# Performance work log

Measured on AMD Instinct MI355X. Metric: run time of the kernel, lower is better.

Reference implementation:

```python
import math
import jax, jax.numpy as jnp
from jax import lax

D_MODEL = 2048
BATCH = 8
SEQ = 2048
DEPTH = 2

N_EVEN = (DEPTH + 1) // 2
N_ODD = DEPTH // 2
MIX_HALF = D_MODEL // 2
Q_BLOCK = 128
MAX_POS_OFFSET = 1024
RMS_EPS = 1e-6

MLA_NOPE = 128
MLA_ROPE = 64
MLA_V = 128
MLA_HEADS = MIX_HALF // MLA_V
MLA_Q_RANK = D_MODEL // 4
MLA_KV_RANK = D_MODEL // 4
ROPE_THETA = 10000.0

GLA_HEADS = 4
GLA_DK = MIX_HALF // 2 // GLA_HEADS
GLA_DV = MIX_HALF // GLA_HEADS
GLA_GATE_RANK = 16
GLA_GATE_NORM = 16.0
GLA_CHUNK = 64

S5_WIDTH = MIX_HALF
S5_GROUP = 16
S5_GROUPS = S5_WIDTH // S5_GROUP
S5_STATE = 64
S5_DT_MIN = 0.001
S5_DT_MAX = 0.1

DIFF_DQK = 64
DIFF_DV = 2 * DIFF_DQK
DIFF_HEADS = MIX_HALF // DIFF_DV

FFN_HIDDEN = -(-8 * D_MODEL // (3 * 256)) * 256

EVEN_SIZES = (MLA_Q_RANK, MLA_KV_RANK, MLA_ROPE,
              GLA_HEADS * GLA_DK, GLA_HEADS * GLA_DK, GLA_HEADS * GLA_DV,
              GLA_GATE_RANK, GLA_HEADS * GLA_DV)
EVEN_COLS = (MLA_Q_RANK + MLA_KV_RANK + MLA_ROPE + 2 * GLA_HEADS * GLA_DK
             + 2 * GLA_HEADS * GLA_DV + GLA_GATE_RANK)
ODD_SIZES = (S5_WIDTH, DIFF_HEADS * 2 * DIFF_DQK, DIFF_HEADS * 2 * DIFF_DQK, DIFF_HEADS * DIFF_DV)
ODD_COLS = S5_WIDTH + 4 * DIFF_HEADS * DIFF_DQK + DIFF_HEADS * DIFF_DV


def rms_norm(x, g):
    xf = x.astype(jnp.float32)
    y = xf * lax.rsqrt(jnp.mean(xf * xf, axis=-1, keepdims=True) + RMS_EPS)
    return y.astype(x.dtype) * g


def split_cols(t, sizes):
    idx, acc = [], 0
    for s in sizes[:-1]:
        acc += s
        idx.append(acc)
    return jnp.split(t, idx, axis=-1)


def apply_rope(t, pos):
    half = t.shape[-1] // 2
    inv_freq = ROPE_THETA ** (-jnp.arange(half, dtype=jnp.float32) / half)
    ang = pos.astype(jnp.float32)[..., None] * inv_freq
    ang = ang.reshape(ang.shape[:2] + (1,) * (t.ndim - 3) + (half,))
    cos, sin = jnp.cos(ang), jnp.sin(ang)
    tf = t.astype(jnp.float32)
    t1, t2 = tf[..., :half], tf[..., half:]
    return jnp.concatenate([t1 * cos - t2 * sin, t2 * cos + t1 * sin], axis=-1).astype(t.dtype)


def to_blocks(t):
    b, s = t.shape[:2]
    return jnp.moveaxis(t.reshape((b, s // Q_BLOCK, Q_BLOCK) + t.shape[2:]), 1, 0)


def from_blocks(t):
    nb, b = t.shape[:2]
    return jnp.moveaxis(t, 0, 1).reshape((b, nb * t.shape[2]) + t.shape[3:])


def alibi_slopes(n_heads):
    return jnp.exp2(-8.0 * jnp.arange(1, n_heads + 1, dtype=jnp.float32) / n_heads)


def mla_attention(q_nope, q_rope, k_nope, k_rope, v):
    s_len = q_nope.shape[1]
    scale = (MLA_NOPE + MLA_ROPE) ** -0.5
    k_idx = jnp.arange(s_len)

    def block(args):
        qn, qr, start = args
        s = (jnp.einsum('bqhd,bkhd->bhqk', qn, k_nope)
             + jnp.einsum('bqhd,bkd->bhqk', qr, k_rope)).astype(jnp.float32) * scale
        mask = k_idx[None, :] <= (start + jnp.arange(Q_BLOCK))[:, None]
        p = jax.nn.softmax(jnp.where(mask, s, -jnp.inf), axis=-1).astype(v.dtype)
        return jnp.einsum('bhqk,bkhd->bqhd', p, v)

    starts = jnp.arange(s_len // Q_BLOCK, dtype=jnp.int32) * Q_BLOCK
    out = lax.map(block, (to_blocks(q_nope), to_blocks(q_rope), starts))
    return from_blocks(out)


def gla_chunked(q, k, v, log_a):
    b, s_len, h, dk = q.shape
    dv = v.shape[-1]
    nc = s_len // GLA_CHUNK

    def chunks(t):
        return t.reshape(b, nc, GLA_CHUNK, h, t.shape[-1]).transpose(1, 0, 3, 2, 4)

    causal = jnp.tril(jnp.ones((GLA_CHUNK, GLA_CHUNK), dtype=bool))[None, None, :, :, None]

    def step(state, inp):
        qc, kc, vc, gc = inp
        cum = jnp.cumsum(gc, axis=2)
        o_inter = jnp.einsum('bhid,bhde->bhie', qc * jnp.exp(cum), state)
        rel = cum[:, :, :, None, :] - cum[:, :, None, :, :]
        decay = jnp.exp(jnp.where(causal, rel, -jnp.inf))
        attn = jnp.einsum('bhid,bhjd,bhijd->bhij', qc, kc, decay)
        o_intra = jnp.einsum('bhij,bhje->bhie', attn, vc)
        last = cum[:, :, -1:, :]
        new_state = (jnp.exp(last[:, :, 0, :])[..., None] * state
                     + jnp.einsum('bhjd,bhje->bhde', kc * jnp.exp(last - cum), vc))
        return new_state, o_inter + o_intra

    state0 = jnp.zeros((b, h, dk, dv), jnp.float32)
    _, out = lax.scan(step, state0, (chunks(q), chunks(k), chunks(v), chunks(log_a)))
    return out.transpose(1, 0, 3, 2, 4).reshape(b, s_len, h, dv)


def _complex_affine_combine(e1, e2):
    a1r, a1i, b1r, b1i = e1
    a2r, a2i, b2r, b2i = e2
    return (a2r * a1r - a2i * a1i, a2r * a1i + a2i * a1r,
            a2r * b1r - a2i * b1i + b2r, a2r * b1i + a2i * b1r + b2i)


def s5_mixer(u, a_re, a_im, log_dt, b_re, b_im, c_re, c_im, d_skip, w_glu, b_glu):
    f32 = jnp.float32
    bsz, s_len, _ = u.shape
    uf = u.astype(f32).reshape(bsz, s_len, S5_GROUPS, S5_GROUP)
    dt = jnp.exp(log_dt.astype(f32))[:, None]
    lr, li = a_re.astype(f32), a_im.astype(f32)
    mag = jnp.exp(lr * dt)
    abar_r, abar_i = mag * jnp.cos(li * dt), mag * jnp.sin(li * dt)
    den = lr * lr + li * li
    zr, zi = abar_r - 1.0, abar_i
    fr = (zr * lr + zi * li) / den
    fi = (zi * lr - zr * li) / den
    br, bi = b_re.astype(f32), b_im.astype(f32)
    bbar_r = fr[..., None] * br - fi[..., None] * bi
    bbar_i = fr[..., None] * bi + fi[..., None] * br
    bu_r = jnp.einsum('gnp,bsgp->bsgn', bbar_r, uf)
    bu_i = jnp.einsum('gnp,bsgp->bsgn', bbar_i, uf)
    a_r = jnp.broadcast_to(abar_r, (1, s_len, S5_GROUPS, S5_STATE))
    a_i = jnp.broadcast_to(abar_i, (1, s_len, S5_GROUPS, S5_STATE))
    _, _, x_r, x_i = lax.associative_scan(_complex_affine_combine, (a_r, a_i, bu_r, bu_i), axis=1)
    y = (jnp.einsum('gpn,bsgn->bsgp', c_re.astype(f32), x_r)
         - jnp.einsum('gpn,bsgn->bsgp', c_im.astype(f32), x_i)
         + d_skip.astype(f32) * uf).reshape(bsz, s_len, S5_WIDTH)
    z = jax.nn.gelu(y)
    out = z * jax.nn.sigmoid(z @ w_glu.astype(f32) + b_glu.astype(f32))
    return out.astype(u.dtype)


def diff_attention(q, k, v, pos, lam, slopes):
    s_len = q.shape[1]
    scale = DIFF_DQK ** -0.5
    k_idx = jnp.arange(s_len)

    def block(args):
        qb, pb, start = args
        s = jnp.einsum('bqhcd,bkhcd->bhcqk', qb, k).astype(jnp.float32) * scale
        dist = jnp.abs(pb[:, :, None] - pos[:, None, :]).astype(jnp.float32)
        s = s - slopes[None, :, None, None, None] * dist[:, None, None]
        mask = k_idx[None, :] <= (start + jnp.arange(Q_BLOCK))[:, None]
        p = jax.nn.softmax(jnp.where(mask, s, -jnp.inf), axis=-1)
        attn = (p[:, :, 0] - lam * p[:, :, 1]).astype(v.dtype)
        return jnp.einsum('bhqk,bkhd->bqhd', attn, v)

    starts = jnp.arange(s_len // Q_BLOCK, dtype=jnp.int32) * Q_BLOCK
    out = lax.map(block, (to_blocks(q), to_blocks(pos), starts))
    return from_blocks(out)


def mla_gla_mixer(hn, pos, w_in, q_norm, w_uq, kv_norm, w_ukv, w_gate_up, b_gate, g_norm, w_out):
    bsz, s_len, _ = hn.shape
    c_q, c_kv, k_rope, g_q, g_k, g_v, g_lr, g_out = split_cols(hn @ w_in, EVEN_SIZES)
    q = (rms_norm(c_q, q_norm) @ w_uq).reshape(bsz, s_len, MLA_HEADS, MLA_NOPE + MLA_ROPE)
    q_nope, q_rope = q[..., :MLA_NOPE], apply_rope(q[..., MLA_NOPE:], pos)
    kv = (rms_norm(c_kv, kv_norm) @ w_ukv).reshape(bsz, s_len, MLA_HEADS, MLA_NOPE + MLA_V)
    k_nope, v = kv[..., :MLA_NOPE], kv[..., MLA_NOPE:]
    o_mla = mla_attention(q_nope, q_rope, k_nope, apply_rope(k_rope, pos), v)
    o_mla = o_mla.reshape(bsz, s_len, MLA_HEADS * MLA_V)
    f32 = jnp.float32
    gq = g_q.reshape(bsz, s_len, GLA_HEADS, GLA_DK).astype(f32) * GLA_DK ** -0.5
    gk = g_k.reshape(bsz, s_len, GLA_HEADS, GLA_DK).astype(f32)
    gv = g_v.reshape(bsz, s_len, GLA_HEADS, GLA_DV).astype(f32)
    log_a = jax.nn.log_sigmoid((g_lr @ w_gate_up + b_gate).astype(f32)) / GLA_GATE_NORM
    log_a = log_a.reshape(bsz, s_len, GLA_HEADS, GLA_DK)
    o = rms_norm(gla_chunked(gq, gk, gv, log_a).astype(hn.dtype), g_norm)
    o_gla = o.reshape(bsz, s_len, GLA_HEADS * GLA_DV) * jax.nn.silu(g_out)
    return jnp.concatenate([o_mla, o_gla], axis=-1) @ w_out


def s5_diff_mixer(hn, pos, slopes, lambda_init, w_in, a_re, a_im, log_dt, b_re, b_im, c_re, c_im,
                  d_skip, w_glu, b_glu, lq1, lk1, lq2, lk2, d_norm, w_out):
    bsz, s_len, _ = hn.shape
    u, dq, dk, dv = split_cols(hn @ w_in, ODD_SIZES)
    o_s5 = s5_mixer(u, a_re, a_im, log_dt, b_re, b_im, c_re, c_im, d_skip, w_glu, b_glu)
    f32 = jnp.float32
    lam = (jnp.exp(jnp.sum(lq1.astype(f32) * lk1.astype(f32)))
           - jnp.exp(jnp.sum(lq2.astype(f32) * lk2.astype(f32))) + lambda_init)
    q = dq.reshape(bsz, s_len, DIFF_HEADS, 2, DIFF_DQK)
    k = dk.reshape(bsz, s_len, DIFF_HEADS, 2, DIFF_DQK)
    v = dv.reshape(bsz, s_len, DIFF_HEADS, DIFF_DV)
    o = rms_norm(diff_attention(q, k, v, pos, lam, slopes), d_norm) * (1.0 - lambda_init)
    o_diff = o.reshape(bsz, s_len, DIFF_HEADS * DIFF_DV)
    return jnp.concatenate([o_s5, o_diff], axis=-1) @ w_out


def swiglu(h, w_gate, w_up, w_down):
    return (jax.nn.silu(h @ w_gate) * (h @ w_up)) @ w_down


def setup_inputs(seed: int = 0) -> dict:
    key = jax.random.key(seed)
    keys = jax.random.split(key, 48)
    counter = [0]
    f32 = jnp.float32

    def nk():
        counter[0] += 1
        return keys[counter[0] - 1]

    def nrm(shape, fan_in):
        return jax.random.normal(nk(), shape, f32) * fan_in ** -0.5

    def gain(shape):
        return 1.0 + 0.02 * jax.random.normal(nk(), shape, f32)

    def small(shape, s):
        return s * jax.random.normal(nk(), shape, f32)

    x = jax.random.normal(nk(), (BATCH, SEQ, D_MODEL), f32)
    positions = (jax.random.randint(nk(), (BATCH, 1), 0, MAX_POS_OFFSET, dtype=jnp.int32)
# ... rest of the reference not shown
```

## Files before the change

kernel.hip:

```cpp
#include <hip/hip_runtime.h>
#include <hip/hip_cooperative_groups.h>
#include <cstdio>
#include <cstdint>
#include <cmath>
namespace cg = cooperative_groups;

#define DI __device__ __forceinline__
#define LAS __attribute__((address_space(3)))
typedef unsigned short bf16_t;
typedef short bf16x8 __attribute__((ext_vector_type(8)));
typedef short s16x4 __attribute__((ext_vector_type(4)));
typedef float f32x4 __attribute__((ext_vector_type(4)));
typedef float f32x2 __attribute__((ext_vector_type(2)));
typedef float f32x16 __attribute__((ext_vector_type(16)));
typedef unsigned u32x4 __attribute__((ext_vector_type(4)));
typedef unsigned u32x2 __attribute__((ext_vector_type(2)));
typedef int i32x4 __attribute__((ext_vector_type(4)));
typedef __bf16 bf16x2_t __attribute__((ext_vector_type(2)));

#define MFMA32(a, b, c) __builtin_amdgcn_mfma_f32_32x32x16_bf16((a), (b), (c), 0, 0, 0)
#define MFMA16(a, b, c) __builtin_amdgcn_mfma_f32_16x16x32_bf16((a), (b), (c), 0, 0, 0)
#define LDS_WAIT() asm volatile("s_waitcnt lgkmcnt(0)" ::: "memory")

DI unsigned pk2(float lo, float hi) { f32x2 v = {lo, hi}; bf16x2_t b = __builtin_convertvector(v, bf16x2_t); return __builtin_bit_cast(unsigned, b); }
// ... 49 lines not shown
constexpr size_t WS_ACT = WS_PROJ;
static_assert(WS_ACT + (size_t)NTOK * FFH * 2 <= WS_END, "ACT overlay");
static_assert(WS_END <= (size_t)512 * 1024 * 1024, "workspace");

constexpr int LDS_RING = 131072, MISC_OFF = LDS_RING, LDS_BYTES = LDS_RING + 1024;

namespace pg8 {
constexpr int BM = 256, BK = 64, HALF = 128, HTB = HALF * BK * 2, NXCD = 8, WGM = 4;
DI int lds_byte(int r, int c) { const int st = (r >> 4) * 2 + (c >> 5), rr = r & 15, cc = c & 31, ob = rr * 64 + cc * 2; return st * 1024 + (ob ^ (((ob >> 9) & 1) << 5)); }
DI void stage_rc(int b, int& R, int& C) { const int st = b / 1024, sb = b % 1024, swz = sb ^ (((sb >> 9) & 1) << 5); R = (st >> 1) * 16 + swz / 64; C = (st & 1) * 32 + (swz % 64) / 2; }
DI int perm32(int rho) { const int n = rho >> 4, i = rho & 15; return 8 * (i >> 2) + 4 * n + (i & 3); }

struct Unit { int pm, pn; };
struct Gemm { const bf16_t* A; const bf16_t* Bt; int M, N, K, lda; };

struct StaticOrder {
    int nM, nN, nwg, G, c;
    DI void init(int M, int N, int G_, int c_) { nM = M / BM; nN = N / BM; nwg = nM * nN; G = G_; c = c_; }
    DI bool next(int i, Unit& u) const {
        const long L = (long)i * G + c; if (L >= nwg) return false;
        int wgid = (int)L; { const int q = nwg / NXCD, r = nwg % NXCD, xcd = wgid % NXCD, off = wgid / NXCD; wgid = (xcd < r ? xcd * (q + 1) : r * (q + 1) + (xcd - r) * q) + off; }
        const int nig = WGM * nN, gid = wgid / nig, fm = gid * WGM, gsz = (nM - fm) < WGM ? (nM - fm) : WGM;
        u.pm = fm + ((wgid % nig) % gsz); u.pn = (wgid % nig) / gsz; return true;
    }
};


struct EpiBf16 {
    static constexpr bool PERM = true;
    bf16_t* O; int ldc; int split_pn; bf16_t* O2; int ld2; const float* ss;
    DI void operator()(const f32x4 (&acc)[2][2][4][2], const Unit& u, int wr, int wc, int fr, int fq) const {
        const int row0 = u.pm * BM + wr * 64 + fr;
        const bool sp = u.pn >= split_pn;
        bf16_t* base = sp ? O2 : O; const int ld = sp ? ld2 : ldc;
        const int col0 = (sp ? 0 : u.pn * BM) + wc * 32 + 8 * fq;
        float rsv[8];
#pragma unroll
        for (int q = 0; q < 8; ++q) rsv[q] = ss ? ss[row0 + (q >> 2) * HALF + (q & 3) * 16] : 0.f;
#pragma unroll
        for (int q = 0; q < 8; ++q) rsv[q] = ss ? 1.f / sqrtf(rsv[q] * (1.f / DM) + RMS_EPS) : 1.f;
#pragma unroll
        for (int ai = 0; ai < 2; ++ai)
#pragma unroll
            for (int m = 0; m < 4; ++m) { const int row = row0 + ai * HALF + m * 16; bf16_t* rowp = base + (size_t)row * ld + col0;
                const float rs = rsv[ai * 4 + m];
#pragma unroll
                for (int bj = 0; bj < 2; ++bj) { if (sp && bj == 1) continue;
                    const f32x4 v0 = acc[ai][bj][m][0] * rs, v1 = acc[ai][bj][m][1] * rs;
                    u32x4 w; w.x = pk2(v0[0], v0[1]); w.y = pk2(v0[2], v0[3]); w.z = pk2(v1[0], v1[1]); w.w = pk2(v1[2], v1[3]);
                    *(u32x4*)(rowp + bj * HALF) = w; } }
    }
};
struct EpiNone { static constexpr bool PERM = true; DI void operator()(const f32x4 (&acc)[2][2][4][2], const Unit& u, int wr, int wc, int fr, int fq) const { float t = 0.f;
#pragma unroll
    for (int a = 0; a < 2; ++a) for (int b = 0; b < 2; ++b) for (int m = 0; m < 4; ++m) for (int n = 0; n < 2; ++n) t += acc[a][b][m][n][0];
    asm volatile("" :: "v"(t)); } };
struct EpiResF32 {
    static constexpr bool PERM = false;
    const float* base; float* out; int ldc; bf16_t* hb; float* ss;
    DI void operator()(const f32x4 (&acc)[2][2][4][2], const Unit& u, int wr, int wc, int fr, int fq) const {
        const int col0 = u.pn * BM + wc * 32 + 4 * fq;
#pragma unroll
        for (int ai = 0; ai < 2; ++ai) {
            f32x4 pre[4][2][2];
#pragma unroll
            for (int m = 0; m < 4; ++m) { const size_t off = (size_t)(u.pm * BM + ai * HALF + wr * 64 + m * 16 + fr) * ldc + col0;
#pragma unroll
                for (int bj = 0; bj < 2; ++bj)
#pragma unroll
                    for (int n = 0; n < 2; ++n) pre[m][bj][n] = *(const f32x4*)(base + off + bj * HALF + n * 16); }
            asm volatile("" ::: "memory");
#pragma unroll
            for (int m = 0; m < 4; ++m) { const int row = u.pm * BM + ai * HALF + wr * 64 + m * 16 + fr; const size_t off = (size_t)row * ldc + col0;
                float sq = 0.f;
#pragma unroll
                for (int bj = 0; bj < 2; ++bj)
#pragma unroll
                    for (int n = 0; n < 2; ++n) { const f32x4 bs = pre[m][bj][n]; const f32x4 v = bs + acc[ai][bj][m][n];
                        *(f32x4*)(out + off + bj * HALF + n * 16) = v;
                        if (ss) sq += (v.x * v.x + v.y * v.y) + (v.z * v.z + v.w * v.w);
                        if (hb) { u32x2 w; w.x = pk2(v.x, v.y); w.y = pk2(v.z, v.w); *(u32x2*)(hb + off + bj * HALF + n * 16) = w; } }
                if (ss) { sq += __shfl_xor(sq, 16); sq += __shfl_xor(sq, 32); if (fq == 0) atomicAdd(ss + row, sq); } }
        }
    }
};
struct EpiResNormOut {
    static constexpr bool PERM = false;
    const float* base; float* out; int ldc; float* ss; unsigned* cnt; const float* g;
    DI void operator()(f32x4 (&acc)[2][2][4][2], const Unit& u, int wr, int wc, int fr, int fq) const {
        const int col0 = u.pn * BM + wc * 32 + 4 * fq;
#pragma unroll
        for (int ai = 0; ai < 2; ++ai) {
            f32x4 pre[4][2][2];
#pragma unroll
            for (int m = 0; m < 4; ++m) { const size_t off = (size_t)(u.pm * BM + ai * HALF + wr * 64 + m * 16 + fr) * ldc + col0;
#pragma unroll
                for (int bj = 0; bj < 2; ++bj)
#pragma unroll
                    for (int n = 0; n < 2; ++n) pre[m][bj][n] = *(const f32x4*)(base + off + bj * HALF + n * 16); }
            asm volatile("" ::: "memory");
#pragma unroll
            for (int m = 0; m < 4; ++m) { const int row = u.pm * BM + ai * HALF + wr * 64 + m * 16 + fr;
                float sq = 0.f;
#pragma unroll
                for (int bj = 0; bj < 2; ++bj)
#pragma unroll
                    for (int n = 0; n < 2; ++n) { const f32x4 v = pre[m][bj][n] + acc[ai][bj][m][n]; acc[ai][bj][m][n] = v; sq += (v.x * v.x + v.y * v.y) + (v.z * v.z + v.w * v.w); }
                sq += __shfl_xor(sq, 16); sq += __shfl_xor(sq, 32); if (fq == 0) atomicAdd(ss + row, sq); }
        }
        asm volatile("s_waitcnt vmcnt(0)" ::: "memory");
        unsigned* cw = cnt + 32 * u.pm;
        if (fr == 0 && fq == 0) __hip_atomic_fetch_add(cw, 1u, __ATOMIC_RELAXED, __HIP_MEMORY_SCOPE_AGENT);
        { unsigned sp = 0; while ((unsigned)__builtin_amdgcn_readfirstlane((int)__hip_atomic_load(cw, __ATOMIC_RELAXED, __HIP_MEMORY_SCOPE_AGENT)) < 64u) { __builtin_amdgcn_s_sleep(2); if (++sp > (1u << 20)) break; } }
        asm volatile("" ::: "memory");
        f32x4 gv[2][2];
#pragma unroll
        for (int bj = 0; bj < 2; ++bj)
#pragma unroll
            for (int n = 0; n < 2; ++n) gv[bj][n] = *(const f32x4*)(g + col0 + bj * HALF + n * 16);
#pragma unroll
        for (int ai = 0; ai < 2; ++ai)
#pragma unroll
            for (int m = 0; m < 4; ++m) { const int row = u.pm * BM + ai * HALF + wr * 64 + m * 16 + fr; const size_t off = (size_t)row * ldc + col0;
                const float rs = 1.f / sqrtf(__hip_atomic_load(ss + row, __ATOMIC_RELAXED, __HIP_MEMORY_SCOPE_AGENT) * (1.f / DM) + RMS_EPS);
#pragma unroll
                for (int bj = 0; bj < 2; ++bj)
#pragma unroll
                    for (int n = 0; n < 2; ++n) *(f32x4*)(out + off + bj * HALF + n * 16) = acc[ai][bj][m][n] * rs * gv[bj][n]; }
    }
};
struct EpiSwiGLU {
    static constexpr bool PERM = true;
    bf16_t* O; int ldc; const float* ss;
    DI void operator()(const f32x4 (&acc)[2][2][4][2], const Unit& u, int wr, int wc, int fr, int fq) const {
        const int row0 = u.pm * BM + wr * 64 + fr, col0 = u.pn * HALF + wc * 32 + 8 * fq;
        float rsv[8];
#pragma unroll
        for (int q = 0; q < 8; ++q) rsv[q] = ss[row0 + (q >> 2) * HALF + (q & 3) * 16];
#pragma unroll
        for (int q = 0; q < 8; ++q) rsv[q] = 1.f / sqrtf(rsv[q] * (1.f / DM) + RMS_EPS);
#pragma unroll
        for (int ai = 0; ai < 2; ++ai)
#pragma unroll
            for (int m = 0; m < 4; ++m) { const int row = row0 + ai * HALF + m * 16; bf16_t* rowp = O + (size_t)row * ldc + col0;
                const float rs = rsv[ai * 4 + m];
                float r[8];
#pragma unroll
                for (int n = 0; n < 2; ++n)
#pragma unroll
                    for (int j = 0; j < 4; ++j) { const float g = acc[ai][0][m][n][j] * rs, up = acc[ai][1][m][n][j] * rs; r[n * 4 + j] = siluf_(g) * up; }
                u32x4 w; w.x = pk2(r[0], r[1]); w.y = pk2(r[2], r[3]); w.z = pk2(r[4], r[5]); w.w = pk2(r[6], r[7]);
                *(u32x4*)rowp = w; }
    }
};
struct EpiGLU {
    static constexpr bool PERM = true;
    const bf16_t* Z; int ldz; const float* bias; bf16_t* O; int ldc;
    DI void operator()(const f32x4 (&acc)[2][2][4][2], const Unit& u, int wr, int wc, int fr, int fq) const {
        const int row0 = u.pm * BM + wr * 64 + fr, col0 = u.pn * BM + wc * 32 + 8 * fq;
#pragma unroll
        for (int bj = 0; bj < 2; ++bj) {
            const f32x4 b0 = *(const f32x4*)(bias + col0 + bj * HALF), b1 = *(const f32x4*)(bias + col0 + bj * HALF + 4);
#pragma unroll
            for (int ai = 0; ai < 2; ++ai)
#pragma unroll
                for (int m = 0; m < 4; ++m) { const size_t r = (size_t)(row0 + ai * HALF + m * 16);
                    const u32x4 zz = *(const u32x4*)(Z + r * ldz + col0 + bj * HALF);
                    const f32x4 v0 = acc[ai][bj][m][0] + b0, v1 = acc[ai][bj][m][1] + b1;
                    u32x4 w;
                    w.x = pk2(bflo(zz.x) * sigmoidf_(v0[0]), bfhi(zz.x) * sigmoidf_(v0[1]));
                    w.y = pk2(bflo(zz.y) * sigmoidf_(v0[2]), bfhi(zz.y) * sigmoidf_(v0[3]));
                    w.z = pk2(bflo(zz.z) * sigmoidf_(v1[0]), bfhi(zz.z) * sigmoidf_(v1[1]));
                    w.w = pk2(bflo(zz.w) * sigmoidf_(v1[2]), bfhi(zz.w) * sigmoidf_(v1[3]));
                    *(u32x4*)(O + r * ldc + col0 + bj * HALF) = w; }
        }
    }
};

#ifndef GEMM_SP2
#define GEMM_SP2 true
#endif
template <class Epi, bool SP2 = GEMM_SP2>
DI void gemm_phase(LAS unsigned char* lds, const Gemm g, const StaticOrder& S, const Epi& E, int wv) {
    const int tid_ = tid_from_wave(wv);
    const int tid = tid_, wid = __builtin_amdgcn_readfirstlane(tid >> 6), lane = tid & 63, wr = wid >> 2, wc = wid & 3, fr = lane & 15, fq = lane >> 4;
    const int K = g.K, nt = K / BK, lda = g.lda;
    unsigned voffA[2], voffB[2];
#pragma unroll
    for (int i = 0; i < 2; ++i) { int R, C; stage_rc(tid * 16 + i * 8192, R, C); const int Rb = Epi::PERM ? ((R & ~31) + perm32(R & 31)) : R;
        voffA[i] = (unsigned)(R * lda + C) * 2u; voffB[i] = (unsigned)(Rb * K + C) * 2u; }
    const size_t kstep = (size_t)(BK * 2);
    const size_t hstepA = (size_t)HALF * lda * 2, hstepB = (size_t)HALF * K * 2;
    const size_t tstepA = 2 * hstepA, tstepB = 2 * hstepB;
    const unsigned ldsw = (unsigned)wid * 1024u;
    const int aoff = lds_byte(wr * 64 + fr, fq * 8), boff = lds_byte(wc * 32 + fr, fq * 8);
#define PG8_SA(b, h) (((b) * 2 + (h)) * HTB)
#define PG8_SB(b, h) ((4 + (b) * 2 + (h)) * HTB)
#define PG8_STAGE(bufoff, gbase, voff) do { _Pragma("unroll") for (int _i = 0; _i < 2; ++_i) \
        __builtin_amdgcn_global_load_lds((const unsigned*)((const char*)(gbase) + (voff)[_i]), (LAS unsigned*)(lds + (bufoff) + ldsw + _i * 8192), 16, 0, 0); } while (0)
#define PG8_LDA(dst, b, h) do { _Pragma("unroll") for (int m = 0; m < 4; ++m) _Pragma("unroll") for (int k = 0; k < 2; ++k) dst[m][k] = *(const LAS bf16x8*)(lds + PG8_SA(b, h) + aoff + m * 2048 + k * 1024); } while (0)
#define PG8_LDB(dst, b, h) do { _Pragma("unroll") for (int n = 0; n < 2; ++n) _Pragma("unroll") for (int k = 0; k < 2; ++k) dst[n][k] = *(const LAS bf16x8*)(lds + PG8_SB(b, h) + boff + n * 2048 + k * 1024); } while (0)
#define PG8_MMA(ai, bj, At, Bt) do { __builtin_amdgcn_s_setprio(1); _Pragma("unroll") for (int m = 0; m < 4; ++m) _Pragma("unroll") for (int n = 0; n < 2; ++n) _Pragma("unroll") for (int k = 0; k < 2; ++k) \
        acc[ai][bj][m][n] = __builtin_amdgcn_mfma_f32_16x16x32_bf16(Bt[n][k], At[m][k], acc[ai][bj][m][n], 0, 0, 0); __builtin_amdgcn_s_setprio(0); } while (0)
#define PG8_WAIT_V(n) asm volatile("s_waitcnt vmcnt(" #n ")" ::: "memory")
#define PG8_WAIT_L(n) asm volatile("s_waitcnt lgkmcnt(" #n ")" ::: "memory")
#define PG8_BAR __builtin_amdgcn_s_barrier()
#define PG8_SCHED __builtin_amdgcn_sched_barrier(0)
    Unit cur, nxt; int ui = 0;
    if (!S.next(0, cur)) return;
    f32x4 acc[2][2][4][2];
#pragma unroll
// ... 248 lines not shown
    unsigned koff[NKC]; const unsigned voff0 = (unsigned)((tid >> 4) * vpitch + 8 * (tid & 15));
#pragma unroll
    for (int i_ = 0; i_ < NKC; ++i_) { const int c_ = tid + 512 * i_, key_ = c_ / CPR, ch_ = c_ - key_ * CPR;
        koff[i_] = (MLA && ch_ >= 16) ? (unsigned)(key_ * k2pitch + 8 * (ch_ - 16)) : (unsigned)(key_ * kpitch + 8 * ch_); }
#define FL_GLOAD(t) do { const bf16_t* kt_ = Kp + (size_t)(64 * (t)) * kpitch; const bf16_t* k2t_ = MLA ? K2p + (size_t)(64 * (t)) * k2pitch : Kp; const bf16_t* vt_ = Vp + (size_t)(64 * (t)) * vpitch; \
        _Pragma("unroll") for (int i_ = 0; i_ < NKC; ++i_) { const int c_ = tid + 512 * i_, key_ = c_ / CPR, ch_ = c_ - key_ * CPR; \
            if (MLA) kreg[i_] = (ch_ < 16) ? *(const u32x4*)(kt_ + koff[i_]) : *(const u32x4*)(k2t_ + koff[i_]); \
            else kreg[i_] = *(const u32x4*)(kt_ + koff[i_]); } \
        vreg[0] = *(const u32x4*)(vt_ + voff0); vreg[1] = *(const u32x4*)(vt_ + (size_t)32 * vpitch + voff0); \
        if (ALIBI) { if (tid < 64) preg = (posb + 64 * (t))[tid]; } } while (0)
#define FL_LSTORE(buf) do { LAS unsigned char* b_ = lds + (buf) * BUFSZ; \
        _Pragma("unroll") for (int i_ = 0; i_ < NKC; ++i_) { const int c_ = tid + 512 * i_, key_ = c_ / CPR, ch_ = c_ - key_ * CPR; *(LAS u32x4*)(b_ + KOFF + key_ * KP + ch_ * 16) = kreg[i_]; } \
        _Pragma("unroll") for (int i_ = 0; i_ < 2; ++i_) { const int c_ = tid + 512 * i_, key_ = c_ >> 4, ch_ = c_ & 15; *(LAS u32x4*)(b_ + VOFF + key_ * VPB + ch_ * 16) = vreg[i_]; } \
        if (ALIBI) { if (tid < 64) *(LAS int*)(b_ + POSOFF + 4 * tid) = preg; \
              \
            { const u32x4 w_ = kreg[0]; float a0_ = bflo(w_.x), a1_ = bfhi(w_.x), a2_ = bflo(w_.y), a3_ = bfhi(w_.y), a4_ = bflo(w_.z), a5_ = bfhi(w_.z), a6_ = bflo(w_.w), a7_ = bfhi(w_.w); \
              float q_ = (a0_ * a0_ + a1_ * a1_) + (a2_ * a2_ + a3_ * a3_) + (a4_ * a4_ + a5_ * a5_) + (a6_ * a6_ + a7_ * a7_); \
              q_ += DPPF(q_, 0xB1); q_ += DPPF(q_, 0x4E); q_ += DPPF(q_, 0x141); q_ = fmaxf(q_, DPPF(q_, 0x140)); \
              q_ = fmaxf(q_, __shfl_xor(q_, 16)); q_ = fmaxf(q_, __shfl_xor(q_, 32)); \
              if (lane == 0) *(LAS float*)(b_ + STATOFF + 4 * wid) = q_; } \
            if (tid < 64) { int mn_ = preg, mx_ = preg; \
              _Pragma("unroll") for (int o_ = 1; o_ < 64; o_ <<= 1) { const int a_ = __shfl_xor(mn_, o_), c_ = __shfl_xor(mx_, o_); mn_ = a_ < mn_ ? a_ : mn_; mx_ = c_ > mx_ ? c_ : mx_; } \
              if (tid == 0) { *(LAS int*)(b_ + STATOFF + 32) = mn_; *(LAS int*)(b_ + STATOFF + 36) = mx_; } } } } while (0)
    float mrun = -INFINITY, lrun = 0.f;
#pragma unroll
    for (int d = 0; d < 4; ++d)
#pragma unroll
        for (int r = 0; r < 16; ++r) o[d][r] = 0.f;
    float qn = 0.f;
    if (ALIBI) {
#pragma unroll
        for (int s = 0; s < DQK / 16; ++s) { const u32x4 w = __builtin_bit_cast(u32x4, qf[s]);
            qn += (bflo(w.x) * bflo(w.x) + bfhi(w.x) * bfhi(w.x)) + (bflo(w.y) * bflo(w.y) + bfhi(w.y) * bfhi(w.y)) + (bflo(w.z) * bflo(w.z) + bfhi(w.z) * bfhi(w.z)) + (bflo(w.w) * bflo(w.w) + bfhi(w.w) * bfhi(w.w)); }
        qn += __shfl_xor(qn, 32);
        qn = sqrtf(qn) * 1.02f;
    }
    FL_GLOAD(REV ? NT - 1 : 0); FL_LSTORE(0);
    __syncthreads();
    const int i16 = lane & 15, g16 = (lane >> 4) & 1;
    for (int it = 0; it < NT; ++it) {
        const int t = REV ? NT - 1 - it : it;
        const int buf = it & 1;
        if (it + 1 < NT) FL_GLOAD(REV ? t - 1 : t + 1);
        bool skip = false;
        if (ALIBI) {
            const LAS unsigned char* sb = lds + buf * BUFSZ + STATOFF;
            const f32x4 s0 = *(const LAS f32x4*)sb, s1 = *(const LAS f32x4*)(sb + 16);
            const float k2 = fmaxf(fmaxf(fmaxf(s0.x, s0.y), fmaxf(s0.z, s0.w)), fmaxf(fmaxf(s1.x, s1.y), fmaxf(s1.z, s1.w)));
            const int pmn = *(const LAS int*)(sb + 32), pmx = *(const LAS int*)(sb + 36);
            int dm = posq - pmx; const int dm2 = pmn - posq; dm = dm > dm2 ? dm : dm2; dm = dm > 0 ? dm : 0;
            const bool c = (qn * sqrtf(k2) * 1.02f - slope_l2 * (float)dm - mrun) < -40.f;
            skip = __all(c) != 0;
        }
        if (64 * t <= qw0 + 31 && !skip) {
            const LAS unsigned char* kb = lds + buf * BUFSZ + KOFF + r32 * KP + hi * 16;
            f32x16 p0, p1;
#pragma unroll
            for (int r = 0; r < 16; ++r) { p0[r] = 0.f; p1[r] = 0.f; }
#pragma unroll
            for (int s = 0; s < DQK / 16; ++s) {
                const bf16x8 a0 = *(const LAS bf16x8*)(kb + s * 32), a1 = *(const LAS bf16x8*)(kb + 32 * KP + s * 32);
                p0 = MFMA32(a0, qf[s], p0); p1 = MFMA32(a1, qf[s], p1);
                if ((s & 3) == 3) __builtin_amdgcn_sched_barrier(0);
            }
            if (ALIBI) {
                const LAS unsigned char* pb = lds + buf * BUFSZ + POSOFF;
#pragma unroll
                for (int g = 0; g < 4; ++g) {
                    const i32x4 k0 = *(const LAS i32x4*)(pb + (8 * g + 4 * hi) * 4), k1 = *(const LAS i32x4*)(pb + (32 + 8 * g + 4 * hi) * 4);
#pragma unroll
                    for (int j = 0; j < 4; ++j) {
                        int d0 = posq - k0[j]; d0 = d0 < 0 ? -d0 : d0; int d1 = posq - k1[j]; d1 = d1 < 0 ? -d1 : d1;
                        p0[4 * g + j] -= slope_l2 * (float)d0; p1[4 * g + j] -= slope_l2 * (float)d1;
                    }
                }
            }
            if (64 * t + 63 > qw0) {
#pragma unroll
                for (int r = 0; r < 16; ++r) { const int key = 64 * t + crow(r, hi); if (key > qrow) p0[r] = -INFINITY; if (key + 32 > qrow) p1[r] = -INFINITY; }
            }
            float rm = fmaxf(p0[0], p1[0]);
#pragma unroll
            for (int r = 1; r < 16; ++r) rm = fmaxf(rm, fmaxf(p0[r], p1[r]));
            rm = fmaxf(rm, __shfl_xor(rm, 32));
            const float mnew = fmaxf(mrun, rm);
            if (__any(mnew > mrun)) {
                const float alpha = __builtin_amdgcn_exp2f(mrun - mnew);
                lrun *= alpha;
#pragma unroll
                for (int d = 0; d < 4; ++d)
#pragma unroll
                    for (int r = 0; r < 16; ++r) o[d][r] *= alpha;
            }
            mrun = mnew;
            float ps = 0.f;
#pragma unroll
            for (int r = 0; r < 16; ++r) { p0[r] = __builtin_amdgcn_exp2f(p0[r] - mnew); p1[r] = __builtin_amdgcn_exp2f(p1[r] - mnew); ps += p0[r] + p1[r]; }
            lrun += ps;
            bf16x8 pf[4];
            { u32x4 w;
              w.x = pk2(p0[0], p0[1]); w.y = pk2(p0[2], p0[3]); w.z = pk2(p0[4], p0[5]); w.w = pk2(p0[6], p0[7]); pf[0] = __builtin_bit_cast(bf16x8, w);
              w.x = pk2(p0[8], p0[9]); w.y = pk2(p0[10], p0[11]); w.z = pk2(p0[12], p0[13]); w.w = pk2(p0[14], p0[15]); pf[1] = __builtin_bit_cast(bf16x8, w);
              w.x = pk2(p1[0], p1[1]); w.y = pk2(p1[2], p1[3]); w.z = pk2(p1[4], p1[5]); w.w = pk2(p1[6], p1[7]); pf[2] = __builtin_bit_cast(bf16x8, w);
              w.x = pk2(p1[8], p1[9]); w.y = pk2(p1[10], p1[11]); w.z = pk2(p1[12], p1[13]); w.w = pk2(p1[14], p1[15]); pf[3] = __builtin_bit_cast(bf16x8, w); }
            const LAS unsigned char* vb = lds + buf * BUFSZ + VOFF + (4 * hi + (i16 >> 2)) * VPB + (16 * g16 + 4 * (i16 & 3)) * 2;
#pragma unroll
            for (int d = 0; d < 4; ++d)
#pragma unroll
                for (int s = 0; s < 4; ++s) {
                    const s16x4 lo = tr_read(vb + (16 * s) * VPB + d * 64), hh = tr_read(vb + (16 * s + 8) * VPB + d * 64);
                    o[d] = MFMA32(cat8(lo, hh), pf[s], o[d]);
                }
        }
        if (it + 1 < NT) FL_LSTORE(buf ^ 1);
        __syncthreads();
    }
    lrun += __shfl_xor(lrun, 32);
    const float il = 1.f / lrun;
#pragma unroll
    for (int d = 0; d < 4; ++d)
#pragma unroll
        for (int r = 0; r < 16; ++r) o[d][r] *= il;
#undef FL_GLOAD
#undef FL_LSTORE
}

DI void mla_unit(int wv, const Params& P, LAS unsigned char* lds, int u) {
    const int qb = 7 - (u >> 6), bh = u & 63, b = bh >> 3, h = bh & 7;
    const int tid_ = tid_from_wave(wv);
    const int tid = tid_, lane = tid & 63, r32 = lane & 31, hi = lane >> 5;
    const int wid = __builtin_amdgcn_readfirstlane(tid >> 6);
    const int q0 = 256 * qb, qrow = q0 + 32 * wid + r32;
    const size_t tok = (size_t)b * SEQ + qrow;
    const bf16_t* Q = (const bf16_t*)(P.ws + WS_Q); const bf16_t* KV = (const bf16_t*)(P.ws + WS_KV); const bf16_t* SM = (const bf16_t*)(P.ws + WS_SMALL);
    bf16_t* MIX = (bf16_t*)(P.ws + WS_HN);
    const int* pos = (const int*)P.in[1];
    const float qscale = 0.07216878364870322f * LOG2E;
    bf16x8 qf[12];
    const bf16_t* qp = Q + tok * Q_LD + h * 192 + 8 * hi;
#pragma unroll
    for (int s = 0; s < 8; ++s) {
        const u32x4 w = *(const u32x4*)(qp + 16 * s);
        u32x4 o; o.x = pk2(bflo(w.x) * qscale, bfhi(w.x) * qscale); o.y = pk2(bflo(w.y) * qscale, bfhi(w.y) * qscale);
        o.z = pk2(bflo(w.z) * qscale, bfhi(w.z) * qscale); o.w = pk2(bflo(w.w) * qscale, bfhi(w.w) * qscale);
        qf[s] = __builtin_bit_cast(bf16x8, o);
    }
#pragma unroll
    for (int s = 0; s < 2; ++s) {
        const u32x4 w1 = *(const u32x4*)(qp + 16 * (8 + s)), w2 = *(const u32x4*)(qp + 16 * (10 + s));
        float t1[8] = {bflo(w1.x), bfhi(w1.x), bflo(w1.y), bfhi(w1.y), bflo(w1.z), bfhi(w1.z), bflo(w1.w), bfhi(w1.w)};
        float t2[8] = {bflo(w2.x), bfhi(w2.x), bflo(w2.y), bfhi(w2.y), bflo(w2.z), bfhi(w2.z), bflo(w2.w), bfhi(w2.w)};
        float o1[8], o2[8];
        const float* tab = (const float*)((const unsigned char*)P.out + ((size_t)32 << 20)) + tok * 64 + 16 * s + 8 * hi;
        const f32x4 c0 = *(const f32x4*)tab, c1 = *(const f32x4*)(tab + 4), s0 = *(const f32x4*)(tab + 32), s1 = *(const f32x4*)(tab + 36);
        const float csv[8] = {c0.x, c0.y, c0.z, c0.w, c1.x, c1.y, c1.z, c1.w}, snv[8] = {s0.x, s0.y, s0.z, s0.w, s1.x, s1.y, s1.z, s1.w};
#pragma unroll
        for (int jj = 0; jj < 8; ++jj) {
            const float cs = csv[jj], sn = snv[jj];
            o1[jj] = (t1[jj] * cs - t2[jj] * sn) * qscale; o2[jj] = (t2[jj] * cs + t1[jj] * sn) * qscale;
        }
        u32x4 a, c; a.x = pk2(o1[0], o1[1]); a.y = pk2(o1[2], o1[3]); a.z = pk2(o1[4], o1[5]); a.w = pk2(o1[6], o1[7]);
        c.x = pk2(o2[0], o2[1]); c.y = pk2(o2[2], o2[3]); c.z = pk2(o2[4], o2[5]); c.w = pk2(o2[6], o2[7]);
        qf[8 + s] = __builtin_bit_cast(bf16x8, a); qf[10 + s] = __builtin_bit_cast(bf16x8, c);
    }
    f32x16 o[4];
    flash_unit<192, false, true>(wv, lds, qf, KV + (size_t)b * SEQ * KV_LD + h * 256, KV_LD, SM + (size_t)b * SEQ * SMALL_LD, SMALL_LD,
                                 KV + (size_t)b * SEQ * KV_LD + h * 256 + 128, KV_LD, nullptr, q0, 0, 0.f, o);
    bf16_t* op = MIX + tok * DM + h * 128;
#pragma unroll
    for (int d = 0; d < 4; ++d)
#pragma unroll
        for (int g = 0; g < 4; ++g) { u32x2 w; w.x = pk2(o[d][4 * g], o[d][4 * g + 1]); w.y = pk2(o[d][4 * g + 2], o[d][4 * g + 3]); *(u32x2*)(op + 32 * d + 8 * g + 4 * hi) = w; }
}

DI void diff_unit(int wv, const Params& P, LAS unsigned char* lds, int u) {
    const int qb = 7 - (u >> 6), bh = u & 63, b = bh >> 3, h = bh & 7;
    const int tid_ = tid_from_wave(wv);
    const int tid = tid_, lane = tid & 63, r32 = lane & 31, hi = lane >> 5;
    const int wid = __builtin_amdgcn_readfirstlane(tid >> 6);
    const int q0 = 256 * qb, qrow = q0 + 32 * wid + r32;
    const size_t tok = (size_t)b * SEQ + qrow;
    const bf16_t* PR = (const bf16_t*)(P.ws + WS_PROJ);
    bf16_t* MIX = (bf16_t*)(P.ws + WS_HN);
    const int* pos = (const int*)P.in[1];
    const float qscale = 0.125f * LOG2E;
    const float slope_l2 = exp2f(-(float)(h + 1)) * LOG2E;
    const int posq = pos[tok];
    f32x16 o1[4], o2[4];
#pragma unroll
    for (int c = 0; c < 2; ++c) {
        bf16x8 qf[4];
        const bf16_t* qp = PR + tok * PROJ_LD + 1024 + h * 128 + c * 64 + 8 * hi;
#pragma unroll
        for (int s = 0; s < 4; ++s) {
            const u32x4 w = *(const u32x4*)(qp + 16 * s);
            u32x4 o; o.x = pk2(bflo(w.x) * qscale, bfhi(w.x) * qscale); o.y = pk2(bflo(w.y) * qscale, bfhi(w.y) * qscale);
            o.z = pk2(bflo(w.z) * qscale, bfhi(w.z) * qscale); o.w = pk2(bflo(w.w) * qscale, bfhi(w.w) * qscale);
            qf[s] = __builtin_bit_cast(bf16x8, o);
        }
        const bf16_t* kp = PR + (size_t)b * SEQ * PROJ_LD + 2048 + h * 128 + c * 64;
// ... 405 lines not shown
            asm volatile("s_waitcnt vmcnt(0)" ::: "memory");
            const unsigned og = xb_add(&bar[XB_TOP], 1u);
            const unsigned tg = og / nx;
            if (og + 1u == (tg + 1u) * nx) xb_add(&bar[XB_TOPGEN], 1u);
            else XB_SPIN(xb_ld(&bar[XB_TOPGEN]) == tg, bar);
            __builtin_amdgcn_fence(__ATOMIC_ACQUIRE, "agent");
            xb_add(&bar[XB_XGEN(b.x)], 1u);
            asm volatile("s_waitcnt vmcnt(0)" ::: "memory");
        } else {
            XB_SPIN(xb_ld(&bar[XB_XGEN(b.x)]) == gen, bar);
            __builtin_amdgcn_fence(__ATOMIC_ACQUIRE, "agent");
            asm volatile("s_waitcnt vmcnt(0)" ::: "memory");
        }
    }
    __syncthreads();
}

#ifndef FUSED
#define FUSED 1
#endif
#ifndef DUP_PHASE
#define DUP_PHASE -1
#endif
#ifndef DUP_SUB
#define DUP_SUB 0
#endif
#ifndef EXTRA_SYNCS
#define EXTRA_SYNCS 0
#endif

template <int PH, int REP = 0> DI void run_phase(int wv, const Params& P, LAS unsigned char* lds) {
    const int tid_ = tid_from_wave(wv);
    const int tid = tid_, lane = tid & 63, wave = __builtin_amdgcn_readfirstlane(tid >> 6);
    const int G = gridDim.x, bid = blockIdx.x;
    const int gw = bid * 8 + wave, ngw = G * 8;
    unsigned char* ws = P.ws;
    unsigned* ctl = (unsigned*)(ws + WS_CTL);
    LAS int* qslot = (LAS int*)(lds + MISC_OFF);
    bf16_t* HN = (bf16_t*)(ws + WS_HN); bf16_t* PROJ = (bf16_t*)(ws + WS_PROJ); bf16_t* SMALL = (bf16_t*)(ws + WS_SMALL);
    bf16_t* QB = (bf16_t*)(ws + WS_Q); bf16_t* KVB = (bf16_t*)(ws + WS_KV); bf16_t* ACT = (bf16_t*)(ws + WS_ACT);
    float* H = P.out; float* SS = (float*)(ws + WS_SS);
    if constexpr (PH == 0) {
        if (bid == 0 && tid < 8) ctl[32 * tid] = 0u;
        p0_prologue(P, lds, gw, ngw, wave, lane);
    } else if constexpr (PH == 1) {
        pg8::Gemm g{HN, (const bf16_t*)(ws + WS_WIN0), NTOK, NIN0, DM, DM}; pg8::StaticOrder S; S.init(NTOK, NIN0, G, bid);
        pg8::EpiBf16 E{PROJ, PROJ_LD, 16, SMALL, SMALL_LD, nullptr}; pg8::gemm_phase(lds, g, S, E, wv);
    } else if constexpr (PH == 2) {
        p2_rowpass(P, gw, ngw, lane);
        for (int it = bid; it < 1024; it += G) gla_prep_item(wv, P, lds, it);
    } else if constexpr (PH == 3) {
        { pg8::Gemm g{PROJ, (const bf16_t*)(ws + WS_WUQ), NTOK, 1536, 512, PROJ_LD}; pg8::StaticOrder S; S.init(NTOK, 1536, G, bid);
          pg8::EpiBf16 E{QB, Q_LD, 1 << 30, nullptr, 0, nullptr}; pg8::gemm_phase(lds, g, S, E, wv); }
        { pg8::Gemm g{PROJ + 512, (const bf16_t*)(ws + WS_WUKV), NTOK, 2048, 512, PROJ_LD}; pg8::StaticOrder S; S.init(NTOK, 2048, G, bid);
          pg8::EpiBf16 E{KVB, KV_LD, 1 << 30, nullptr, 0, nullptr}; pg8::gemm_phase(lds, g, S, E, wv); }
        { const int shift = (G >= 224) ? 128 : 0;
          for (int it = bid - shift; it >= 0 && it < 96; it += G) { const int bh = it / 3, sg = it - bh * 3; gla_unit<true>(wv, P, lds, bh >> 2, bh & 3, sg); } }
    } else if constexpr (PH == 4) {
        if (REP == 0 || DUP_SUB != 1) for (;;) {
            if (tid_from_wave(wv) == 0) *qslot = (int)atomicAdd(ctl + 32 + 128 * REP, 1u);
            __syncthreads();
            const int item = *qslot;
            __syncthreads();
            if (item >= 128) break;
            { const int sg = 3 - (item >> 5), bh = item & 31; gla_unit<false>(wv, P, lds, bh >> 2, bh & 3, sg); }
        }
        if (REP == 0 || DUP_SUB != 2) for (;;) {
            if (tid_from_wave(wv) == 0) *qslot = (int)atomicAdd(ctl + 0 + 128 * REP, 1u);
            __syncthreads();
            const int item = *qslot;
            __syncthreads();
            if (item >= 512) break;
            mla_unit(wv, P, lds, item);
        }
    } else if constexpr (PH == 5 || PH == 13) {
        pg8::Gemm g{HN, (const bf16_t*)(ws + (PH == 5 ? WS_WOUT0 : WS_WOUT1)), NTOK, DM, DM, DM}; pg8::StaticOrder S; S.init(NTOK, DM, G, bid);
        pg8::EpiResF32 E{PH == 5 ? P.in[0] : H, H, DM, KVB, SS + (PH == 5 ? 0 : 2) * NTOK}; pg8::gemm_phase(lds, g, S, E, wv);
    } else if constexpr (PH == 7 || PH == 15) {
        pg8::Gemm g{KVB, (const bf16_t*)(ws + (PH == 7 ? WS_WGU0 : WS_WGU1)), NTOK, 2 * FFH, DM, DM}; pg8::StaticOrder S; S.init(NTOK, 2 * FFH, G, bid);
        if (REP == 1 && DUP_SUB == 9) { pg8::EpiNone E{}; pg8::gemm_phase(lds, g, S, E, wv); } else {
        pg8::EpiSwiGLU E{ACT, FFH, SS + (PH == 7 ? 0 : 2) * NTOK}; pg8::gemm_phase(lds, g, S, E, wv); }
    } else if constexpr (PH == 8 || PH == 16) {
        pg8::Gemm g{ACT, (const bf16_t*)(ws + (PH == 8 ? WS_WDN0 : WS_WDN1)), NTOK, DM, FFH, FFH}; pg8::StaticOrder S; S.init(NTOK, DM, G, bid);
        if constexpr (PH == 8) { pg8::EpiResF32 E{H, H, DM, KVB, SS + 1 * NTOK}; pg8::gemm_phase(lds, g, S, E, wv); }
        else { pg8::EpiResNormOut E{H, H, DM, SS + 3 * NTOK, ctl + 2048, P.in[4]}; pg8::gemm_phase(lds, g, S, E, wv); }
    } else if constexpr (PH == 10) {
        pg8::Gemm g{KVB, (const bf16_t*)(ws + WS_WIN1), NTOK, 4096, DM, DM}; pg8::StaticOrder S; S.init(NTOK, 4096, G, bid);
        pg8::EpiBf16 E{PROJ, PROJ_LD, 1 << 30, nullptr, 0, SS + 1 * NTOK}; pg8::gemm_phase(lds, g, S, E, wv);
    } else if constexpr (PH == 11) {
        if (REP == 0 || DUP_SUB != 1) for (;;) {
            if (tid_from_wave(wv) == 0) *qslot = (int)atomicAdd(ctl + 96 + 128 * REP, 1u);
            __syncthreads();
            const int item = *qslot;
            __syncthreads();
            if (item >= 64) break;
            s5_unit(wv, P, lds, item);
        }
        if (REP == 0 || DUP_SUB != 2) for (;;) {
            if (tid_from_wave(wv) == 0) *qslot = (int)atomicAdd(ctl + 64 + 128 * REP, 1u);
            __syncthreads();
            const int item = *qslot;
            __syncthreads();
            if (item >= 512) break;
            diff_unit(wv, P, lds, item);
        }
    } else if constexpr (PH == 12) {
        pg8::Gemm g{QB, (const bf16_t*)(ws + WS_WGLU), NTOK, 1024, 1024, Q_LD}; pg8::StaticOrder S; S.init(NTOK, 1024, G, bid);
        pg8::EpiGLU E{QB, Q_LD, P.in[27], HN, DM}; pg8::gemm_phase(lds, g, S, E, wv);
    } else if constexpr (PH == 17) {
        final_norm_phase(H, P.in[4], SS + 3 * NTOK, gw, ngw, lane);
    }
}

#if FUSED
__global__ void __launch_bounds__(512, 2) hybrid_fwd(Params P) {
    extern __shared__ __attribute__((aligned(16))) unsigned char lds_raw[];
    LAS unsigned char* lds = (LAS unsigned char*)lds_raw;
    cg::grid_group grid = cg::this_grid();
    const int wv = __builtin_amdgcn_readfirstlane((int)threadIdx.x >> 6);
    { LAS unsigned* misc = (LAS unsigned*)(lds + MISC_OFF); if (threadIdx.x < 16) misc[threadIdx.x] = 0u; }
    __syncthreads();
    const XcdBarrier xbar = xcd_barrier_post((unsigned*)(P.ws + WS_CTL) + 4096, (volatile LAS unsigned*)(lds + MISC_OFF + 32));
    if (P.ws == nullptr) grid.sync();
#define SEAM(k) xcd_barrier(xbar)
#define PHASE(k) run_phase<k>(wv, P, lds); SEAM(k); if (DUP_PHASE == k) { run_phase<k, 1>(wv, P, lds); SEAM(k); }
    PHASE(0) PHASE(1) PHASE(2) PHASE(3) PHASE(4) PHASE(5) PHASE(7) PHASE(8)
    PHASE(10) PHASE(11) PHASE(12) PHASE(13) PHASE(15)
    for (int i_ = 0; i_ < EXTRA_SYNCS; ++i_) xcd_barrier(xbar);
    run_phase<16>(wv, P, lds);
#undef PHASE
}
#else
template <int PH> __global__ void __launch_bounds__(512, 2) phase_kernel(Params P) {
    extern __shared__ __attribute__((aligned(16))) unsigned char lds_raw[];
    run_phase<PH>(__builtin_amdgcn_readfirstlane((int)threadIdx.x >> 6), P, (LAS unsigned char*)lds_raw);
}
template <int PH> static void launch_phase(const Params& p, int grid, hipStream_t stream) {
    (void)hipFuncSetAttribute((const void*)phase_kernel<PH>, hipFuncAttributeMaxDynamicSharedMemorySize, LDS_BYTES);
    hipLaunchKernelGGL(phase_kernel<PH>, dim3(grid), dim3(512), LDS_BYTES, stream, p);
}
#endif

extern "C" void kernel_launch(void* const* d_in, const int* in_sizes, int n_in, void* d_out, int out_size, void* d_ws, size_t ws_size, hipStream_t stream) {
    static int grid = 0;
    if (grid == 0) {
        if (n_in != 34 || out_size != NTOK * DM || ws_size < WS_END) { fprintf(stderr, "kernel_launch: unexpected shapes n_in %d out %d ws %zu (need %zu)\n", n_in, out_size, ws_size, (size_t)WS_END); grid = -1; return; }
        int dev = 0, cus = 0;
        (void)hipGetDevice(&dev);
        (void)hipDeviceGetAttribute(&cus, hipDeviceAttributeMultiprocessorCount, dev);
#if FUSED
        int per_cu = 0;
        (void)hipFuncSetAttribute((const void*)hybrid_fwd, hipFuncAttributeMaxDynamicSharedMemorySize, LDS_BYTES);
        (void)hipOccupancyMaxActiveBlocksPerMultiprocessor(&per_cu, (const void*)hybrid_fwd, 512, LDS_BYTES);
        if (per_cu < 1) fprintf(stderr, "kernel_launch: occupancy query says %d blocks per CU\n", per_cu);
#endif
        (void)hipGetLastError();
        grid = cus;
    }
    if (grid < 0) return;
    Params p{};
    for (int i = 0; i < 34; ++i) p.in[i] = (const float*)d_in[i];
    p.out = (float*)d_out; p.ws = (unsigned char*)d_ws;
#if FUSED
    if (hipMemsetAsync((char*)d_ws + WS_CTL, 0, 32768, stream) != hipSuccess) { fprintf(stderr, "kernel_launch: memset of control words failed\n"); return; }
    void* args[] = {&p};
    hipError_t e = hipLaunchCooperativeKernel((const void*)hybrid_fwd, dim3(grid), dim3(512), args, LDS_BYTES, stream);
    if (e != hipSuccess) fprintf(stderr, "cooperative launch failed: %s (grid %d)\n", hipGetErrorString(e), grid);
#else
    launch_phase<0>(p, grid, stream); launch_phase<1>(p, grid, stream); launch_phase<2>(p, grid, stream); launch_phase<3>(p, grid, stream);
    launch_phase<4>(p, grid, stream); launch_phase<5>(p, grid, stream); launch_phase<6>(p, grid, stream); launch_phase<7>(p, grid, stream);
    launch_phase<8>(p, grid, stream); launch_phase<9>(p, grid, stream); launch_phase<10>(p, grid, stream); launch_phase<11>(p, grid, stream);
    launch_phase<12>(p, grid, stream); launch_phase<13>(p, grid, stream); launch_phase<14>(p, grid, stream); launch_phase<15>(p, grid, stream);
    launch_phase<16>(p, grid, stream); launch_phase<17>(p, grid, stream);
#endif
}
```

Measured before the change: 3.518 ms.

## Replace fused residual-norm epilogue spin-wait with separate final norm phase; use permlane32 swap

The last down-projection GEMM no longer computes the final RMSNorm inside its epilogue by spinning on a per-row-block counter until all 64 column tiles have contributed. It now writes the residual and the squared sums, and a grid-wide barrier is followed by a separate final-norm phase. This trades a global barrier and an extra read/write pass over the output for removing the in-epilogue spin-wait, which can stall workgroups unevenly. In the attention kernel, the cross-half max and sum reductions now use permlane32_swap instead of shfl_xor across 32 lanes.

```diff
diff --git a/kernel.hip b/kernel.hip
--- a/kernel.hip
+++ b/kernel.hip
@@ -155,51 +155,6 @@
                         if (hb) { u32x2 w; w.x = pk2(v.x, v.y); w.y = pk2(v.z, v.w); *(u32x2*)(hb + off + bj * HALF + n * 16) = w; } }
                 if (ss) { sq += __shfl_xor(sq, 16); sq += __shfl_xor(sq, 32); if (fq == 0) atomicAdd(ss + row, sq); } }
         }
-    }
-};
-struct EpiResNormOut {
-    static constexpr bool PERM = false;
-    const float* base; float* out; int ldc; float* ss; unsigned* cnt; const float* g;
-    DI void operator()(f32x4 (&acc)[2][2][4][2], const Unit& u, int wr, int wc, int fr, int fq) const {
-        const int col0 = u.pn * BM + wc * 32 + 4 * fq;
-#pragma unroll
-        for (int ai = 0; ai < 2; ++ai) {
-            f32x4 pre[4][2][2];
-#pragma unroll
-            for (int m = 0; m < 4; ++m) { const size_t off = (size_t)(u.pm * BM + ai * HALF + wr * 64 + m * 16 + fr) * ldc + col0;
-#pragma unroll
-                for (int bj = 0; bj < 2; ++bj)
-#pragma unroll
-                    for (int n = 0; n < 2; ++n) pre[m][bj][n] = *(const f32x4*)(base + off + bj * HALF + n * 16); }
-            asm volatile("" ::: "memory");
-#pragma unroll
-            for (int m = 0; m < 4; ++m) { const int row = u.pm * BM + ai * HALF + wr * 64 + m * 16 + fr;
-                float sq = 0.f;
-#pragma unroll
-                for (int bj = 0; bj < 2; ++bj)
-#pragma unroll
-                    for (int n = 0; n < 2; ++n) { const f32x4 v = pre[m][bj][n] + acc[ai][bj][m][n]; acc[ai][bj][m][n] = v; sq += (v.x * v.x + v.y * v.y) + (v.z * v.z + v.w * v.w); }
-                sq += __shfl_xor(sq, 16); sq += __shfl_xor(sq, 32); if (fq == 0) atomicAdd(ss + row, sq); }
-        }
-        asm volatile("s_waitcnt vmcnt(0)" ::: "memory");
-        unsigned* cw = cnt + 32 * u.pm;
-        if (fr == 0 && fq == 0) __hip_atomic_fetch_add(cw, 1u, __ATOMIC_RELAXED, __HIP_MEMORY_SCOPE_AGENT);
-        { unsigned sp = 0; while ((unsigned)__builtin_amdgcn_readfirstlane((int)__hip_atomic_load(cw, __ATOMIC_RELAXED, __HIP_MEMORY_SCOPE_AGENT)) < 64u) { __builtin_amdgcn_s_sleep(2); if (++sp > (1u << 20)) break; } }
-        asm volatile("" ::: "memory");
-        f32x4 gv[2][2];
-#pragma unroll
-        for (int bj = 0; bj < 2; ++bj)
-#pragma unroll
-            for (int n = 0; n < 2; ++n) gv[bj][n] = *(const f32x4*)(g + col0 + bj * HALF + n * 16);
-#pragma unroll
-        for (int ai = 0; ai < 2; ++ai)
-#pragma unroll
-            for (int m = 0; m < 4; ++m) { const int row = u.pm * BM + ai * HALF + wr * 64 + m * 16 + fr; const size_t off = (size_t)row * ldc + col0;
-                const float rs = 1.f / sqrtf(__hip_atomic_load(ss + row, __ATOMIC_RELAXED, __HIP_MEMORY_SCOPE_AGENT) * (1.f / DM) + RMS_EPS);
-#pragma unroll
-                for (int bj = 0; bj < 2; ++bj)
-#pragma unroll
-                    for (int n = 0; n < 2; ++n) *(f32x4*)(out + off + bj * HALF + n * 16) = acc[ai][bj][m][n] * rs * gv[bj][n]; }
     }
 };
 struct EpiSwiGLU {
@@ -614,7 +569,7 @@
             float rm = fmaxf(p0[0], p1[0]);
 #pragma unroll
             for (int r = 1; r < 16; ++r) rm = fmaxf(rm, fmaxf(p0[r], p1[r]));
-            rm = fmaxf(rm, __shfl_xor(rm, 32));
+            { auto rr_ = __builtin_amdgcn_permlane32_swap(__float_as_uint(rm), __float_as_uint(rm), false, false); rm = fmaxf(__uint_as_float(rr_[0]), __uint_as_float(rr_[1])); }
             const float mnew = fmaxf(mrun, rm);
             if (__any(mnew > mrun)) {
                 const float alpha = __builtin_amdgcn_exp2f(mrun - mnew);
@@ -647,7 +602,7 @@
         if (it + 1 < NT) FL_LSTORE(buf ^ 1);
         __syncthreads();
     }
-    lrun += __shfl_xor(lrun, 32);
+    { auto rr_ = __builtin_amdgcn_permlane32_swap(__float_as_uint(lrun), __float_as_uint(lrun), false, false); lrun = __uint_as_float(rr_[0]) + __uint_as_float(rr_[1]); }
     const float il = 1.f / lrun;
 #pragma unroll
     for (int d = 0; d < 4; ++d)
@@ -1219,8 +1174,7 @@
         pg8::EpiSwiGLU E{ACT, FFH, SS + (PH == 7 ? 0 : 2) * NTOK}; pg8::gemm_phase(lds, g, S, E, wv); }
     } else if constexpr (PH == 8 || PH == 16) {
         pg8::Gemm g{ACT, (const bf16_t*)(ws + (PH == 8 ? WS_WDN0 : WS_WDN1)), NTOK, DM, FFH, FFH}; pg8::StaticOrder S; S.init(NTOK, DM, G, bid);
-        if constexpr (PH == 8) { pg8::EpiResF32 E{H, H, DM, KVB, SS + 1 * NTOK}; pg8::gemm_phase(lds, g, S, E, wv); }
-        else { pg8::EpiResNormOut E{H, H, DM, SS + 3 * NTOK, ctl + 2048, P.in[4]}; pg8::gemm_phase(lds, g, S, E, wv); }
+        pg8::EpiResF32 E{H, H, DM, PH == 8 ? KVB : nullptr, SS + (PH == 8 ? 1 : 3) * NTOK}; pg8::gemm_phase(lds, g, S, E, wv);
     } else if constexpr (PH == 10) {
         pg8::Gemm g{KVB, (const bf16_t*)(ws + WS_WIN1), NTOK, 4096, DM, DM}; pg8::StaticOrder S; S.init(NTOK, 4096, G, bid);
         pg8::EpiBf16 E{PROJ, PROJ_LD, 1 << 30, nullptr, 0, SS + 1 * NTOK}; pg8::gemm_phase(lds, g, S, E, wv);
@@ -1262,9 +1216,9 @@
 #define SEAM(k) xcd_barrier(xbar)
 #define PHASE(k) run_phase<k>(wv, P, lds); SEAM(k); if (DUP_PHASE == k) { run_phase<k, 1>(wv, P, lds); SEAM(k); }
     PHASE(0) PHASE(1) PHASE(2) PHASE(3) PHASE(4) PHASE(5) PHASE(7) PHASE(8)
-    PHASE(10) PHASE(11) PHASE(12) PHASE(13) PHASE(15)
+    PHASE(10) PHASE(11) PHASE(12) PHASE(13) PHASE(15) PHASE(16)
     for (int i_ = 0; i_ < EXTRA_SYNCS; ++i_) xcd_barrier(xbar);
-    run_phase<16>(wv, P, lds);
+    run_phase<17>(wv, P, lds);
 #undef PHASE
 }
 #else
```

After: 3.485 ms. Within noise of the previous version (-1.0%).
